# Performance work log

Measured on AMD Instinct MI355X. Metric: run time of the kernel, lower is better.

Reference implementation:

```python
import math
import jax
import jax.numpy as jnp
from jax import lax

D_MODEL = 2048
BATCH = 4
SEQ = 8192
DEPTH = 2

GRID_W = 64
CTX_LEN = 256
HEAD_DIM = 128
ROPE_THETA = 10000.0

WA_HEADS = 8
WA_KV_HEADS = 2
WINDOW = 128
WA_BLOCK = 128

DF_HEADS = 8
DF_QK_DIM = 64
DF_V_DIM = 2 * DF_QK_DIM
DF_Q_BLOCK = 128

DN_HEADS = 8
DN_DK = 128
DN_DV = 128
DN_CONV = 3
DN_CHUNK = 64

D_FF = 5632
FFN_CONV = 3

LN_EPS = 1e-6
RMS_EPS = 1e-6
DEEPNORM_ALPHA = (2 * DEPTH) ** 0.25
DEEPNORM_BETA = (8 * DEPTH) ** -0.25

WA_Q = WA_HEADS * HEAD_DIM
WA_KV = WA_KV_HEADS * HEAD_DIM
DF_QK = DF_HEADS * 2 * DF_QK_DIM
DF_V = DF_HEADS * DF_V_DIM
DN_QK = DN_HEADS * DN_DK
DN_V = DN_HEADS * DN_DV
DN_QKV = 2 * DN_QK + DN_V
IN_SPLITS = (WA_Q, WA_KV, WA_KV, DF_QK, DF_QK, DF_V, DN_QKV, DN_V, 2 * DN_HEADS, 2 * DN_HEADS, 3 * D_MODEL)
IN_WIDTH = sum(IN_SPLITS)

f32 = jnp.float32


def layer_norm(x, g=None, b=None):
    xf = x.astype(f32)
    mu = jnp.mean(xf, axis=-1, keepdims=True)
    var = jnp.mean(jnp.square(xf - mu), axis=-1, keepdims=True)
    y = (xf - mu) * lax.rsqrt(var + LN_EPS)
    if g is not None:
        y = y * g.astype(f32) + b.astype(f32)
    return y.astype(x.dtype)


def rms_norm(x, w):
    xf = x.astype(f32)
    return xf * lax.rsqrt(jnp.mean(jnp.square(xf), axis=-1, keepdims=True) + RMS_EPS) * w.astype(f32)


def l2_normalize(x):
    return x * lax.rsqrt(jnp.sum(jnp.square(x), axis=-1, keepdims=True) + 1e-6)


def ada_ln(x, shift, scale):
    return layer_norm(x) * (1 + scale[:, None]) + shift[:, None]


def dwconv_centred(x, w, b=None):
    k = w.shape[0]
    pad = k // 2
    n = x.shape[1]
    xp = jnp.pad(x, ((0, 0), (pad, pad), (0, 0)))
    y = xp[:, 0:n] * w[0]
    for i in range(1, k):
        y = y + xp[:, i:i + n] * w[i]
    return y if b is None else y + b


def axial_rope_tables(n, dim):
    rows = n // GRID_W
    row = jnp.repeat(jnp.arange(rows, dtype=f32), GRID_W)
    col = jnp.tile(jnp.arange(GRID_W, dtype=f32), rows)
    axis_dim = dim // 2
    inv_freq = ROPE_THETA ** (-jnp.arange(0, axis_dim, 2, dtype=f32) / axis_dim)
    ang_r = row[:, None] * inv_freq[None]
    ang_c = col[:, None] * inv_freq[None]
    ang = jnp.concatenate([ang_r, ang_r, ang_c, ang_c], axis=-1)
    return jnp.cos(ang), jnp.sin(ang)


def apply_axial_rope(x, cos, sin):
    x1, x2, x3, x4 = jnp.split(x.astype(f32), 4, axis=-1)
    rot = jnp.concatenate([-x2, x1, -x4, x3], axis=-1)
    return (x.astype(f32) * cos[:, None, :] + rot * sin[:, None, :]).astype(x.dtype)


def _in_split(p):
    offs, acc = [], 0
    for w in IN_SPLITS[:-1]:
        acc += w
        offs.append(acc)
    return jnp.split(p, offs, axis=-1)


def window_sink_attention(q, k, v, ck, cv, sink):
    bsz, n, h, d = q.shape
    g = h // WA_KV_HEADS
    nb = n // WA_BLOCK
    scale = d ** -0.5
    qb = q.reshape(bsz, nb, WA_BLOCK, WA_KV_HEADS, g, d)

    def band(t):
        tp = jnp.pad(t, ((0, 0), (WA_BLOCK, WA_BLOCK), (0, 0), (0, 0)))
        tp = tp.reshape(bsz, nb + 2, WA_BLOCK, WA_KV_HEADS, d)
        return jnp.concatenate([tp[:, :-2], tp[:, 1:-1], tp[:, 2:]], axis=2)

    kb, vb = band(k), band(v)
    s_loc = jnp.einsum('bnqkgd,bnjkd->bnkgqj', qb, kb).astype(f32) * scale
    qpos = jnp.arange(nb)[:, None] * WA_BLOCK + jnp.arange(WA_BLOCK)[None]
    kpos = jnp.arange(nb)[:, None] * WA_BLOCK - WA_BLOCK + jnp.arange(3 * WA_BLOCK)[None]
    kp = kpos[:, None, :]
    valid = (kp >= 0) & (kp < n) & (jnp.abs(kp - qpos[:, :, None]) <= WINDOW)
    s_loc = jnp.where(valid[None, :, None, None], s_loc, -jnp.inf)
    s_ctx = jnp.einsum('bnqkgd,bjkd->bnkgqj', qb, ck).astype(f32) * scale
    sink_b = sink.astype(f32).reshape(WA_KV_HEADS, g)[None, None, :, :, None, None]
    m = jnp.maximum(jnp.maximum(s_loc.max(-1, keepdims=True), s_ctx.max(-1, keepdims=True)), sink_b)
    p_loc = jnp.exp(s_loc - m)
    p_ctx = jnp.exp(s_ctx - m)
    inv_den = 1.0 / (p_loc.sum(-1, keepdims=True) + p_ctx.sum(-1, keepdims=True) + jnp.exp(sink_b - m))
    o = (jnp.einsum('bnkgqj,bnjkd->bnqkgd', p_loc * inv_den, vb.astype(f32))
         + jnp.einsum('bnkgqj,bjkd->bnqkgd', p_ctx * inv_den, cv.astype(f32)))
    return o.reshape(bsz, n, h * d)


def ctx_sink_attention(q, k, v, sink):
    bsz, L, h, d = q.shape
    g = h // WA_KV_HEADS
    qg = q.reshape(bsz, L, WA_KV_HEADS, g, d)
    s = jnp.einsum('bqkgd,bjkd->bkgqj', qg, k).astype(f32) * d ** -0.5
    sink_b = sink.astype(f32).reshape(WA_KV_HEADS, g)[None, :, :, None, None]
    m = jnp.maximum(s.max(-1, keepdims=True), sink_b)
    p = jnp.exp(s - m)
    p = p / (p.sum(-1, keepdims=True) + jnp.exp(sink_b - m))
    return jnp.einsum('bkgqj,bjkd->bqkgd', p, v.astype(f32)).reshape(bsz, L, h * d)


def diff_attend(q1, q2, k1, k2, v, lam):
    scale = q1.shape[-1] ** -0.5
    s1 = jnp.einsum('bqhd,bkhd->bhqk', q1, k1).astype(f32) * scale
    s2 = jnp.einsum('bqhd,bkhd->bhqk', q2, k2).astype(f32) * scale
    w = jax.nn.softmax(s1, axis=-1) - lam * jax.nn.softmax(s2, axis=-1)
    return jnp.einsum('bhqk,bkhd->bqhd', w, v.astype(f32))


def diff_attention_blocks(q1, q2, k1, k2, v, lam):
    bsz, n, h, dq = q1.shape
    nb = n // DF_Q_BLOCK

    def blocks(t):
        return jnp.moveaxis(t.reshape(bsz, nb, DF_Q_BLOCK, h, dq), 1, 0)

    o = lax.map(lambda qq: diff_attend(qq[0], qq[1], k1, k2, v, lam), (blocks(q1), blocks(q2)))
    return jnp.moveaxis(o, 0, 1).reshape(bsz, n, h, v.shape[-1])


def diff_post(o, subln, lam_init):
    bsz, n = o.shape[:2]
    return (rms_norm(o, subln) * (1.0 - lam_init)).reshape(bsz, n, DF_V)


def gdn_prep(qkv, conv_w):
    qkv = jax.nn.silu(dwconv_centred(qkv, conv_w)).astype(f32)
    q, k, v = jnp.split(qkv, [DN_QK, 2 * DN_QK], axis=-1)
    bsz, n = q.shape[:2]
    q = l2_normalize(q.reshape(bsz, n, DN_HEADS, DN_DK)) * DN_DK ** -0.5
    k = l2_normalize(k.reshape(bsz, n, DN_HEADS, DN_DK))
    v = v.reshape(bsz, n, DN_HEADS, DN_DV)
    return q, k, v


def gdn_gates(a, b, a_log, dt_bias):
    bsz, n = a.shape[:2]
    a = a.astype(f32).reshape(bsz, n, 2, DN_HEADS)
    b = b.astype(f32).reshape(bsz, n, 2, DN_HEADS)
    g = -jnp.exp(a_log.astype(f32)) * jax.nn.softplus(a + dt_bias.astype(f32))
    return g, jax.nn.sigmoid(b)


def gated_delta_chunked(q, k, v, g, beta, s0, want_out):
    bsz, n, h, dk = k.shape
    dv = v.shape[-1]
    c = DN_CHUNK
    nc = n // c

    def chunks(t):
        return jnp.moveaxis(t.reshape((bsz, nc, c) + t.shape[2:]), 2, 3)

    qc, kc, vc, gc, bc = chunks(q), chunks(k), chunks(v), chunks(g), chunks(beta)
    gcum = jnp.cumsum(gc, axis=-1)
    tril = jnp.tril(jnp.ones((c, c), bool))
    tril_strict = jnp.tril(jnp.ones((c, c), bool), -1)
    decay = jnp.where(tril, jnp.exp(jnp.minimum(gcum[..., :, None] - gcum[..., None, :], 0.0)), 0.0)
    kb = kc * bc[..., None]
    m_low = jnp.where(tril_strict, jnp.einsum('bnhid,bnhjd->bnhij', kb, kc) * decay, 0.0)
    a_mat = m_low + jnp.eye(c, dtype=f32)
    rhs = jnp.concatenate([vc * bc[..., None], kb * jnp.exp(gcum)[..., None]], axis=-1)
    sol = lax.linalg.triangular_solve(a_mat, rhs, left_side=True, lower=True, unit_diagonal=True)
    u, w = sol[..., :dv], sol[..., dv:]
    kdec = kc * jnp.exp(gcum[..., -1:] - gcum)[..., None]
    glast = jnp.exp(gcum[..., -1])
    xs = (u, w, kdec, glast)
    if want_out:
        attn = jnp.einsum('bnhid,bnhjd->bnhij', qc, kc) * decay
        qg = qc * jnp.exp(gcum)[..., None]
        xs = xs + (attn, qg)
    xs = tuple(jnp.moveaxis(t, 1, 0) for t in xs)

    def step(s, inp):
        u_i, w_i, kdec_i, gl_i = inp[:4]
        v_new = u_i - jnp.einsum('bhcd,bhde->bhce', w_i, s)
        s_new = s * gl_i[..., None, None] + jnp.einsum('bhcd,bhce->bhde', kdec_i, v_new)
        o_i = None
        if want_out:
            attn_i, qg_i = inp[4:]
            o_i = jnp.einsum('bhcd,bhde->bhce', qg_i, s) + jnp.einsum('bhij,bhje->bhie', attn_i, v_new)
        return s_new, o_i

    s_final, o = lax.scan(step, s0, xs)
    if not want_out:
        return None, s_final
    o = jnp.moveaxis(jnp.moveaxis(o, 0, 1), 2, 3).reshape(bsz, n, h, dv)
    return o, s_final


def gdn_bidirectional(q, k, v, g, beta, s0, want_out):
    o_f, s_f = gated_delta_chunked(q, k, v, g[:, :, 0], beta[:, :, 0], s0[0], want_out)
    flip = lambda t: jnp.flip(t, axis=1)
    o_b, s_b = gated_delta_chunked(flip(q), flip(k), flip(v), flip(g[:, :, 1]), flip(beta[:, :, 1]), s0[1], want_out)
    o = o_f + flip(o_b) if want_out else None
    return o, (s_f, s_b)


def gdn_output(o, z, w):
    bsz, n = z.shape[:2]
    zf = z.astype(f32).reshape(bsz, n, DN_HEADS, DN_DV)
    return (rms_norm(o, w) * jax.nn.silu(zf)).reshape(bsz, n, DN_V)


def merge_branches(ya, yb, yc, gates, w_pa, w_pb, w_pc, w_o):
    dt = w_o.dtype
    ga, gb, gc = jnp.split(jax.nn.sigmoid(gates.astype(f32)), 3, axis=-1)
    m = ga * (ya.astype(dt) @ w_pa) + gb * (yb.astype(dt) @ w_pb) + gc * (yc.astype(dt) @ w_pc)
    return m.astype(dt) @ w_o

# ... rest of the reference not shown
```

## Files before the change

kernel.hip:

```cpp
#include <hip/hip_runtime.h>
#include <cstdio>
#include <cstdint>
#include <cmath>
namespace pg8 {
#define PG8_LAS __attribute__((address_space(3)))
typedef unsigned short bf16_t;
typedef short bf16x8 __attribute__((ext_vector_type(8)));
typedef float f32x4 __attribute__((ext_vector_type(4)));
typedef unsigned u32x4 __attribute__((ext_vector_type(4)));
constexpr int BM = 256, BK = 64, HALF = 128, HTB = HALF * BK * 2  , STAGE_BYTES = 8 * HTB, NXCD = 8, WGM = 8;

__host__ __device__ __forceinline__ int lds_byte(int r, int c) { const int st = (r >> 4) * 2 + (c >> 5), rr = r & 15, cc = c & 31, ob = rr * 64 + cc * 2; return st * 1024 + (ob ^ (((ob >> 9) & 1) << 5)); }
__host__ __device__ __forceinline__ void stage_rc(int b, int& R, int& C) { const int st = b / 1024, sb = b % 1024, swz = sb ^ (((sb >> 9) & 1) << 5); R = (st >> 1) * 16 + swz / 64; C = (st & 1) * 32 + (swz % 64) / 2; }
__host__ __device__ __forceinline__ int perm32(int rho) { const int n = rho >> 4, i = rho & 15; return 8 * (i >> 2) + 4 * n + (i & 3); }

struct Unit { int pm, pn; };
struct Gemm { const bf16_t* A; const bf16_t* Bt; int M, N, K, lda; };

struct StaticOrder {
    int nM, nN, nwg, G, c;
    __host__ __device__ void init(int M, int N, int G_, int c_) { nM = M / BM; nN = N / BM; nwg = nM * nN; G = G_; c = c_; }
    __host__ __device__ bool next(int i, Unit& u) const {
        const long L = (long)i * G + c; if (L >= nwg) return false;
        int wgid = (int)L; { const int q = nwg / NXCD, r = nwg % NXCD, xcd = wgid % NXCD, off = wgid / NXCD; wgid = (xcd < r ? xcd * (q + 1) : r * (q + 1) + (xcd - r) * q) + off; }
        const int nig = WGM * nN, gid = wgid / nig, fm = gid * WGM, gsz = (nM - fm) < WGM ? (nM - fm) : WGM;
        u.pm = fm + ((wgid % nig) % gsz); u.pn = (wgid % nig) / gsz; return true;
    }
    __device__ __forceinline__ void a_ready(const Unit&) const {}
    __device__ __forceinline__ void done(const Unit&) const {}
};

__device__ __forceinline__ unsigned cvt_pk_bf16(float lo, float hi) { unsigned r; asm volatile("v_cvt_pk_bf16_f32 %0, %1, %2" : "=v"(r) : "v"(lo), "v"(hi)); return r; }
__device__ __forceinline__ float bf_lo(unsigned w) { return __uint_as_float(w << 16); }
__device__ __forceinline__ float bf_hi(unsigned w) { return __uint_as_float(w & 0xffff0000u); }
__device__ __forceinline__ float sigm(float x) { return 1.0f / (1.0f + __expf(-x)); }

struct EpiF32 {
    static constexpr bool PERM = false, AFTER_DRAIN = false;
    float* C; int ldc;
    __device__ __forceinline__ void operator()(const f32x4 (&acc)[2][2][4][2], const Unit& u, int wr, int wc, int fr, int fq) const {
        const int row0 = u.pm * BM + wr * 64 + fr, col0 = u.pn * BM + wc * 32 + 4 * fq;
#pragma unroll
        for (int ai = 0; ai < 2; ++ai)
#pragma unroll
            for (int m = 0; m < 4; ++m) { float* rowp = C + (size_t)(row0 + ai * HALF + m * 16) * ldc + col0;
#pragma unroll
                for (int bj = 0; bj < 2; ++bj)
#pragma unroll
                    for (int n = 0; n < 2; ++n) *(f32x4*)(rowp + bj * HALF + n * 16) = acc[ai][bj][m][n]; }
    }
};
struct EpiBf16 {
    static constexpr bool PERM = true, AFTER_DRAIN = false;
    bf16_t* O; int ldc;
    __device__ __forceinline__ void operator()(const f32x4 (&acc)[2][2][4][2], const Unit& u, int wr, int wc, int fr, int fq) const {
        const int row0 = u.pm * BM + wr * 64 + fr, col0 = u.pn * BM + wc * 32 + 8 * fq;
#pragma unroll
        for (int ai = 0; ai < 2; ++ai)
#pragma unroll
            for (int m = 0; m < 4; ++m) { bf16_t* rowp = O + (size_t)(row0 + ai * HALF + m * 16) * ldc + col0;
#pragma unroll
                for (int bj = 0; bj < 2; ++bj) { const f32x4 v0 = acc[ai][bj][m][0], v1 = acc[ai][bj][m][1];
                    u32x4 w; w.x = cvt_pk_bf16(v0[0], v0[1]); w.y = cvt_pk_bf16(v0[2], v0[3]); w.z = cvt_pk_bf16(v1[0], v1[1]); w.w = cvt_pk_bf16(v1[2], v1[3]);
// ... 445 lines not shown
    constexpr int NVC = DFF / 8, NRB = HR / 32;
    for (int idx = gt; idx < NRB * NVC; idx += NT) {
        const int rbk = idx / NVC, vc = idx - rbk * NVC, r0 = rbk * 32, tp0 = r0 % RB;
        const bool first_start = (tp0 == 0 || tp0 == CTXL), last_end = (tp0 + 31 == CTXL - 1 || tp0 + 31 == RB - 1);
        const int ca = vc * 8, cbk = DFF + vc * 8;
        float wa[3][8], wb[3][8], ba[8], bb[8];
#pragma unroll
        for (int t = 0; t < 3; ++t) {
#pragma unroll
            for (int k = 0; k < 8; ++k) { wa[t][k] = cw[t * NUP + ca + k]; wb[t][k] = cw[t * NUP + cbk + k]; } }
#pragma unroll
        for (int k = 0; k < 8; ++k) { ba[k] = cb[ca + k]; bb[k] = cb[cbk + k]; }
        const u32x4 z4 = (u32x4){0u, 0u, 0u, 0u};
        u32x4 pa = z4, pb = z4, qa, qb, na, nb;
        if (!first_start) { pa = *(const u32x4*)(U + (size_t)(r0 - 1) * NUP + ca); pb = *(const u32x4*)(U + (size_t)(r0 - 1) * NUP + cbk); }
        qa = *(const u32x4*)(U + (size_t)r0 * NUP + ca); qb = *(const u32x4*)(U + (size_t)r0 * NUP + cbk);
        for (int r = 0; r < 32; ++r) {
            if (r == 31 && last_end) { na = z4; nb = z4; } else { na = *(const u32x4*)(U + (size_t)(r0 + r + 1) * NUP + ca); nb = *(const u32x4*)(U + (size_t)(r0 + r + 1) * NUP + cbk); }
            float o[8];
#pragma unroll
            for (int k = 0; k < 4; ++k) {
                const unsigned a0 = pa[k], a1 = qa[k], a2 = na[k], b0 = pb[k], b1 = qb[k], b2 = nb[k];
                const float xa0 = wa[0][2 * k] * bf_lo(a0) + wa[1][2 * k] * bf_lo(a1) + wa[2][2 * k] * bf_lo(a2) + ba[2 * k];
                const float xa1 = wa[0][2 * k + 1] * bf_hi(a0) + wa[1][2 * k + 1] * bf_hi(a1) + wa[2][2 * k + 1] * bf_hi(a2) + ba[2 * k + 1];
                const float xb0 = wb[0][2 * k] * bf_lo(b0) + wb[1][2 * k] * bf_lo(b1) + wb[2][2 * k] * bf_lo(b2) + bb[2 * k];
                const float xb1 = wb[0][2 * k + 1] * bf_hi(b0) + wb[1][2 * k + 1] * bf_hi(b1) + wb[2][2 * k + 1] * bf_hi(b2) + bb[2 * k + 1];
                o[2 * k] = silu_f(xa0) * xb0; o[2 * k + 1] = silu_f(xa1) * xb1; }
            u32x4 w; w.x = cvt_pk_bf16(o[0], o[1]); w.y = cvt_pk_bf16(o[2], o[3]); w.z = cvt_pk_bf16(o[4], o[5]); w.w = cvt_pk_bf16(o[6], o[7]);
            *(u32x4*)(ACT + (size_t)(r0 + r) * DFF + vc * 8) = w;
            pa = qa; pb = qb; qa = na; qb = nb;
        }
    }
}
template <int DQK>
__device__ __forceinline__ void attn_core(LAS unsigned char* lds, const bf16_t* Qrow, int kc0, const bf16_t* K0, const bf16_t* V0, int n0, const bf16_t* K1, const bf16_t* V1, int n1,
                                          bool mask1, int qpos, int k1pos0, f32x16 (&oT)[4], float& mref, float& lsum) {
    const int tid = tid_opaque(), lane = tid & 63, r32 = lane & 31, hi = lane >> 5;
    bf16x8 qf[DQK / 16];
#pragma unroll
    for (int d0 = 0; d0 < DQK / 16; ++d0) qf[d0] = *(const bf16x8*)(Qrow + d0 * 16 + hi * 8);
    const int srow = tid >> 4, sch = tid & 15;
    const size_t goff0 = (size_t)srow * LDP + sch * 8, goff1 = goff0 + (size_t)32 * LDP;
    const int kl0 = sch * 1024 + ((srow ^ sch) << 4), kl1 = kl0 + 512;
    const int vl0 = ((sch >> 2) * 8 + (srow >> 3)) * 512 + (srow & 7) * 64 + (sch & 3) * 16, vl1 = vl0 + 4 * 512;
    const int nt = n0 + n1;
    const int vbase = (4 * hi + ((lane & 15) >> 2)) * 64 + ((lane >> 4) & 1) * 32 + (lane & 3) * 8;
    u32x4 sk0, sk1, sv0, sv1;
    { const bf16_t* kp = (n0 > 0) ? K0 : K1; const bf16_t* vp = (n0 > 0) ? V0 : V1;
      sk0 = *(const u32x4*)(kp + goff0); sk1 = *(const u32x4*)(kp + goff1); sv0 = *(const u32x4*)(vp + goff0); sv1 = *(const u32x4*)(vp + goff1);
      *(LAS u32x4*)(lds + kl0) = sk0; *(LAS u32x4*)(lds + kl1) = sk1; *(LAS u32x4*)(lds + 32768 + vl0) = sv0; *(LAS u32x4*)(lds + 32768 + vl1) = sv1; }
    __syncthreads();
    for (int t = 0; t < nt; ++t) {
        const int b = t & 1; const bool more = (t + 1 < nt);
        if (more) { const int tn = t + 1; const bf16_t* kp = (tn < n0) ? K0 + (size_t)tn * 64 * LDP : K1 + (size_t)(tn - n0) * 64 * LDP; const bf16_t* vp = (tn < n0) ? V0 + (size_t)tn * 64 * LDP : V1 + (size_t)(tn - n0) * 64 * LDP;
            sk0 = *(const u32x4*)(kp + goff0); sk1 = *(const u32x4*)(kp + goff1); sv0 = *(const u32x4*)(vp + goff0); sv1 = *(const u32x4*)(vp + goff1); }
        LAS const unsigned char* Kb = lds + b * 16384; LAS const unsigned char* Vb = lds + 32768 + b * 16384;
        f32x16 p0, p1;
#pragma unroll
        for (int r = 0; r < 16; ++r) { p0[r] = 0.f; p1[r] = 0.f; }
#pragma unroll
        for (int d0 = 0; d0 < DQK / 16; ++d0) { const int c = (kc0 >> 3) + 2 * d0 + hi; const int off = c * 1024 + ((r32 ^ c) << 4);
            const bf16x8 a0 = *(LAS const bf16x8*)(Kb + off), a1 = *(LAS const bf16x8*)(Kb + off + 512);
            p0 = MFMA32(a0, qf[d0], p0); p1 = MFMA32(a1, qf[d0], p1); }
        if (mask1 && t >= n0) { const int kb = k1pos0 + (t - n0) * 64 + 4 * hi - qpos;
#pragma unroll
            for (int r = 0; r < 16; ++r) { const int dl = kb + (r & 3) + 8 * (r >> 2); if (dl > 128 || dl < -128) p0[r] = -INFINITY; if (dl + 32 > 128 || dl + 32 < -128) p1[r] = -INFINITY; } }
        float tm = fmaxf(p0[0], p1[0]);
#pragma unroll
        for (int r = 1; r < 16; ++r) tm = fmaxf(tm, fmaxf(p0[r], p1[r]));
        tm = fmaxf(tm, __shfl_xor(tm, 32));
        if (__any(tm > mref + 8.0f)) { const float mn = fmaxf(mref, tm); const float al = __builtin_amdgcn_exp2f(mref - mn);
#pragma unroll
            for (int q = 0; q < 4; ++q) oT[q] = oT[q] * al;
            lsum *= al; mref = mn; }
        float rs = 0.f;
#pragma unroll
        for (int r = 0; r < 16; ++r) { p0[r] = __builtin_amdgcn_exp2f(p0[r] - mref); p1[r] = __builtin_amdgcn_exp2f(p1[r] - mref); rs += p0[r] + p1[r]; }
        lsum += rs;
        bf16x8 pw[4];
        pw[0] = pack8(p0[0], p0[1], p0[2], p0[3], p0[4], p0[5], p0[6], p0[7]); pw[1] = pack8(p0[8], p0[9], p0[10], p0[11], p0[12], p0[13], p0[14], p0[15]);
        pw[2] = pack8(p1[0], p1[1], p1[2], p1[3], p1[4], p1[5], p1[6], p1[7]); pw[3] = pack8(p1[8], p1[9], p1[10], p1[11], p1[12], p1[13], p1[14], p1[15]);
#pragma unroll
        for (int q = 0; q < 4; ++q)
#pragma unroll
            for (int ks = 0; ks < 4; ++ks) { LAS const unsigned char* vp = Vb + (q * 8 + 2 * ks) * 512 + vbase; const s16x4 lo = lds_tr(vp), hh = lds_tr(vp + 512);
                const bf16x8 vf = (bf16x8){lo[0], lo[1], lo[2], lo[3], hh[0], hh[1], hh[2], hh[3]};
                oT[q] = MFMA32(vf, pw[ks], oT[q]); }
        if (more) { LAS unsigned char* Kn = lds + (b ^ 1) * 16384; LAS unsigned char* Vn = lds + 32768 + (b ^ 1) * 16384;
            *(LAS u32x4*)(Kn + kl0) = sk0; *(LAS u32x4*)(Kn + kl1) = sk1; *(LAS u32x4*)(Vn + vl0) = sv0; *(LAS u32x4*)(Vn + vl1) = sv1; }
        __syncthreads();
    }
}
__device__ __forceinline__ void attn_store(bf16_t* orow, const f32x16 (&o)[4], int hi) {
#pragma unroll
    for (int q = 0; q < 4; ++q)
#pragma unroll
        for (int g = 0; g < 4; ++g) { u32x2 w; w.x = cvt_pk_bf16(o[q][4 * g], o[q][4 * g + 1]); w.y = cvt_pk_bf16(o[q][4 * g + 2], o[q][4 * g + 3]); *(u32x2*)(orow + 32 * q + 8 * g + 4 * hi) = w; }
}
__device__ __forceinline__ void attnA_unit(const Args& A, LAS unsigned char* lds, int l, int bl, int nb, int pr, bool ctxq, bool dry) {
    const int tid = tid_opaque(), lane = tid & 63, r32 = lane & 31, hi = lane >> 5, wave = __builtin_amdgcn_readfirstlane(tid >> 6);
    bf16_t* P = (bf16_t*)(A.ws + WS_P);
    const int head = 2 * pr + (wave >> 2), kvh = pr >> 1, qloc = nb * 128 + 32 * (wave & 3) + r32;
    const size_t brow = (size_t)bl * RB;
    const size_t qrow = brow + (ctxq ? 0 : CTXL) + qloc;
    const bf16_t* Kc = P + brow * LDP + C_KA + kvh * 128; const bf16_t* Vc = P + brow * LDP + C_VA + kvh * 128;
    int ks = 128 * (nb - 1), ke = 128 * (nb + 2); if (ks < 0) ks = 0; if (ke > SEQ) ke = SEQ;
    const int n1 = ctxq ? 0 : (ke - ks) / 64;
    f32x16 oT[4];
#pragma unroll
    for (int q = 0; q < 4; ++q)
#pragma unroll
        for (int r = 0; r < 16; ++r) oT[q][r] = 0.f;
    float mref = -INFINITY, lsum = 0.f;
    attn_core<128>(lds, P + qrow * LDP + C_QA + head * 128, 0, Kc, Vc, 4, Kc + (size_t)(CTXL + ks) * LDP, Vc + (size_t)(CTXL + ks) * LDP, n1, true, qloc, ks, oT, mref, lsum);
    const float sk = A.in[I_SINK][l * 8 + head] * LOG2E;
    const float mf = fmaxf(mref, sk), sc = __builtin_amdgcn_exp2f(mref - mf);
    lsum += __shfl_xor(lsum, 32);
    const float f = sc / (lsum * sc + __builtin_amdgcn_exp2f(sk - mf));
#pragma unroll
    for (int q = 0; q < 4; ++q) oT[q] = oT[q] * f;
    attn_store(dry ? (bf16_t*)(A.ws + WS_TRASH) + tid * 128 : P + qrow * LDP + C_QA + head * 128, oT, hi);
}
__device__ __forceinline__ void attnB_unit(const Args& A, LAS unsigned char* lds, int l, int bl, int h, int qb, bool ctxq, bool dry) {
    const int tid = tid_opaque(), lane = tid & 63, r32 = lane & 31, hi = lane >> 5, wave = __builtin_amdgcn_readfirstlane(tid >> 6);
    bf16_t* P = (bf16_t*)(A.ws + WS_P);
    const int sub = wave >> 2;
    const size_t brow = (size_t)bl * RB;
    const size_t qrow = brow + (ctxq ? 0 : CTXL) + qb * 128 + 32 * (wave & 3) + r32;
    const bf16_t* Kc = P + brow * LDP + C_KD + h * 128; const bf16_t* Vc = P + brow * LDP + C_VD + h * 128;
    f32x16 oT[4];
#pragma unroll
    for (int q = 0; q < 4; ++q)
#pragma unroll
        for (int r = 0; r < 16; ++r) oT[q][r] = 0.f;
    float mref = -INFINITY, lsum = 0.f;
    attn_core<64>(lds, P + qrow * LDP + C_QD + h * 128 + sub * 64, sub * 64, Kc, Vc, ctxq ? 4 : NCH, Kc, Vc, 0, false, 0, 0, oT, mref, lsum);
    lsum += __shfl_xor(lsum, 32);
    const float inv = 1.0f / lsum;
    LAS float* xch = (LAS float*)lds + (wave & 3) * 4096;
    if (sub == 1) {
#pragma unroll
        for (int q = 0; q < 4; ++q)
#pragma unroll
            for (int r = 0; r < 16; ++r) xch[(q * 16 + r) * 64 + lane] = oT[q][r] * inv;
    }
    __syncthreads();
    if (sub == 0) {
        const float lam = ((const float*)(A.ws + WS_LAM))[2 * l], post = ((const float*)(A.ws + WS_LAM))[2 * l + 1];
        float ss = 0.f;
#pragma unroll
        for (int q = 0; q < 4; ++q)
#pragma unroll
            for (int r = 0; r < 16; ++r) { const float v = oT[q][r] * inv - lam * xch[(q * 16 + r) * 64 + lane]; oT[q][r] = v; ss += v * v; }
        ss += __shfl_xor(ss, 32);
        const float rn = post / sqrtf(ss * (1.0f / 128.0f) + 1e-6f);
        const float* sw = A.in[I_SUBLN] + l * 128;
#pragma unroll
        for (int q = 0; q < 4; ++q)
#pragma unroll
            for (int r = 0; r < 16; ++r) oT[q][r] *= rn * sw[32 * q + 8 * (r >> 2) + 4 * hi + (r & 3)];
        attn_store(dry ? (bf16_t*)(A.ws + WS_TRASH) + tid * 128 : P + qrow * LDP + C_QD + h * 128, oT, hi);
    }
    __syncthreads();
}
__device__ __forceinline__ void ph_attention(const Args& A, LAS unsigned char* lds, int l, int half, int it, bool dry) {
    const int tid = tid_opaque();
    unsigned* ctr = (unsigned*)(A.ws + WS_CTL) + CW_Q + 64 * (2 * it + (dry ? 1 : 0));
    volatile LAS int* qw = (volatile LAS int*)(lds + LDSCTL_OFF + 64);
    constexpr int NB_ = HB * 8 * 64, NA_ = HB * 64 * 4, NBC_ = HB * 8 * 2, NAC_ = HB * 2 * 4;
    const int ntot = NB_ + NA_ + (l == 0 ? NBC_ + NAC_ : 0);
    for (;;) {
        if (tid == 0) *qw = (int)__hip_atomic_fetch_add(ctr, 1u, __ATOMIC_RELAXED, __HIP_MEMORY_SCOPE_AGENT);
        __syncthreads();
        int u = *qw;
        __syncthreads();
        if (u >= ntot) break;
        if (u < NB_) { attnB_unit(A, lds, l, u >> 9, (u >> 6) & 7, u & 63, false, dry); continue; } u -= NB_;
        if (u < NA_) { attnA_unit(A, lds, l, u >> 8, (u >> 2) & 63, u & 3, false, dry); continue; } u -= NA_;
        if (u < NBC_) { attnB_unit(A, lds, l, u >> 4, (u >> 1) & 7, u & 1, true, dry); continue; } u -= NBC_;
        attnA_unit(A, lds, l, u >> 3, (u >> 2) & 1, u & 3, true, dry);
    }
}
constexpr int GL_QN = 0, GL_KN = 17408, GL_RHS = 34816, GL_MM = 100352, GL_GC = 117760, GL_BETA = 118016, GL_EG = 118272, GL_DK = 118528, GPITCH = 272;
__device__ __forceinline__ void gdn_intra_unit(const Args& A, LAS unsigned char* lds, int l, int bl, int ch, int h, int d) {
    const int tid_ = tid_opaque();
    const int tid = tid_, lane = tid & 63, r32 = lane & 31, hi = lane >> 5, wave = __builtin_amdgcn_readfirstlane(tid >> 6);
    const bf16_t* P = (const bf16_t*)(A.ws + WS_P); const float* AB = (const float*)(A.ws + WS_AB);
// ... 257 lines not shown
    extern __shared__ __attribute__((aligned(16))) unsigned char lds_raw[];
    LAS unsigned char* lds = (LAS unsigned char*)lds_raw;
    volatile LAS unsigned* MISC = (volatile LAS unsigned*)(lds + LDSCTL_OFF + 320);
    for (int u = threadIdx.x; u < (LDS_BYTES - LDSCTL_OFF) / 4; u += NTHR) ((LAS unsigned*)(lds + LDSCTL_OFF))[u] = 0u;
    __syncthreads();
    const int lo = A.ph_lo, hi = A.ph_hi, G = gridDim.x, bid = blockIdx.x;
    unsigned char* ws = A.ws;
    XcdBarrier bar; bar.bar = (unsigned*)(ws + WS_CTL) + CW_BAR; bar.x = 0; bar.st = nullptr;
    if (hi - lo > 1) bar = xcd_barrier_post((unsigned*)(ws + WS_CTL) + CW_BAR, MISC + 8);
#ifndef PHMASK
#define PHMASK 0x7fff
#endif
#ifndef DUP_MASK
#define DUP_MASK 0
#endif
#define RUNK(k, id, ...) do { if (((PHMASK >> (k)) & 1) && lo <= (id) && (id) < hi) { \
    if ((DUP_MASK >> (k)) & 1) { dry = true; __VA_ARGS__; xcd_barrier(bar); dry = false; } \
    __VA_ARGS__; if ((id) + 1 < hi) xcd_barrier(bar); } } while (0)
    bool dry = false;
    bf16_t* H = (bf16_t*)(ws + WS_H); bf16_t* P = (bf16_t*)(ws + WS_P);
    RUNK(14, 0, { ph_prologue(A, lds); __syncthreads(); ph_weights(A, lds, 0); });
    for (int it = 0; it < 4; ++it) {
        const int l = it >> 1, half = it & 1, base = 1 + 14 * it;
        if (it == 2) RUNK(0, base + 0, { ph_weights(A, lds, 1); });
        RUNK(1, base + 1, { ph_adaln(A, l, half); });
        RUNK(2, base + 2, {
            pg8::Gemm g{H, (const bf16_t*)(ws + WS_WIN), HR, NWIN, 2048, 2048}; pg8::StaticOrder S; S.init(HR, NWIN, G, bid);
            pg8::EpiInProj E{P, LDP, (float*)(ws + WS_AB), (const float*)(ws + WS_ROPEA), (const float*)(ws + WS_ROPED), A.in[I_ALOG] + l * 16, A.in[I_DTB] + l * 16, 0.08838834764831845f * LOG2E, 0.125f * LOG2E};
            pg8::gemm_phase<pg8::EpiInProj, pg8::StaticOrder, true, true>(lds, g, S, E); });
        RUNK(3, base + 3, { ph_gdn_intra(A, lds, l); });
        RUNK(4, base + 4, { if (bid < HB * 8 * 2) gdn_scan_unit(A, lds, bid >> 4, (bid >> 1) & 7, bid & 1); ph_attention(A, lds, l, half, it, dry); });
        RUNK(5, base + 5, { ph_gdn_post(A, l, dry); });
        RUNK(7, base + 7, {
            pg8::StaticOrder S; S.init(HR, 2048, G, bid); float* TOT = (float*)(ws + WS_TOT); bf16_t* Mo = (bf16_t*)(ws + WS_M);
            { pg8::Gemm g{P + C_QA, (const bf16_t*)(ws + WS_WPA), HR, 2048, 1024, LDP}; pg8::EpiMerge<0> E{P + C_G, LDP, TOT, Mo, 2048}; pg8::gemm_phase<pg8::EpiMerge<0>, pg8::StaticOrder, true, true>(lds, g, S, E); }
            { pg8::Gemm g{P + C_QD, (const bf16_t*)(ws + WS_WPB), HR, 2048, 1024, LDP}; pg8::EpiMerge<1> E{P + C_G + 2048, LDP, TOT, Mo, 2048}; pg8::gemm_phase<pg8::EpiMerge<1>, pg8::StaticOrder, true, true>(lds, g, S, E); }
            { pg8::Gemm g{P + C_Z, (const bf16_t*)(ws + WS_WPC), HR, 2048, 1024, LDP}; pg8::EpiMerge<2> E{P + C_G + 4096, LDP, TOT, Mo, 2048}; pg8::gemm_phase<pg8::EpiMerge<2>, pg8::StaticOrder, true, true>(lds, g, S, E); } });
        RUNK(8, base + 8, {
            pg8::Gemm g{(const bf16_t*)(ws + WS_M), (const bf16_t*)(ws + WS_WO), HR, 2048, 2048, 2048}; pg8::StaticOrder S; S.init(HR, 2048, G, bid);
            pg8::EpiF32 E{(float*)(ws + WS_OX), 2048}; pg8::gemm_phase<pg8::EpiF32, pg8::StaticOrder, true, true>(lds, g, S, E); });
        RUNK(9, base + 9, { ph_resln<true>(A, l, half, (const float*)(ws + WS_OX), 2, A.in[I_LN1G] + l * DM, A.in[I_LN1B] + l * DM, dry); });
        RUNK(10, base + 10, {
            pg8::Gemm g{H, (const bf16_t*)(ws + WS_WUP), HR, NUP, 2048, 2048}; pg8::StaticOrder S; S.init(HR, NUP, G, bid);
            pg8::EpiBf16 E{(bf16_t*)(ws + WS_U), NUP}; pg8::gemm_phase<pg8::EpiBf16, pg8::StaticOrder, true, true>(lds, g, S, E); });
        RUNK(11, base + 11, { ph_convact(A, l); });
        RUNK(12, base + 12, {
            pg8::Gemm g{(const bf16_t*)(ws + WS_ACT), (const bf16_t*)(ws + WS_WDN), HR, 2048, DFF, DFF}; pg8::StaticOrder S; S.init(HR, 2048, G, bid);
            pg8::EpiF32 E{(float*)(ws + WS_FX), 2048}; pg8::gemm_phase<pg8::EpiF32, pg8::StaticOrder, true, true>(lds, g, S, E); });
        RUNK(13, base + 13, { ph_resln<false>(A, l, half, (const float*)(ws + WS_FX), 5, A.in[I_LN2G] + l * DM, A.in[I_LN2B] + l * DM, dry); });
    }
#undef RUNK
}

#ifndef MK_ONE_LAUNCH
#define MK_ONE_LAUNCH 1
#endif
extern "C" void kernel_launch(void* const* d_in, const int* in_sizes, int n_in, void* d_out, int out_size, void* d_ws, size_t ws_size, hipStream_t stream) {
    static int grid = 0;
    if (grid == 0) {
        if (n_in != 29 || out_size != NBATCH * SEQ * DM || ws_size < WS_END) { fprintf(stderr, "kernel_launch: unexpected problem (n_in %d, out %d, ws %zu < %zu)\n", n_in, out_size, ws_size, (size_t)WS_END); grid = -1; return; }
        int dev = 0, cus = 0, per_cu = 0;
        if (hipGetDevice(&dev) != hipSuccess || hipDeviceGetAttribute(&cus, hipDeviceAttributeMultiprocessorCount, dev) != hipSuccess) { grid = -1; return; }
        if (hipFuncSetAttribute((const void*)fwd, hipFuncAttributeMaxDynamicSharedMemorySize, LDS_BYTES) != hipSuccess) { fprintf(stderr, "kernel_launch: hipFuncSetAttribute failed\n"); grid = -1; return; }
        if (hipOccupancyMaxActiveBlocksPerMultiprocessor(&per_cu, (const void*)fwd, NTHR, LDS_BYTES) != hipSuccess || per_cu < 1) fprintf(stderr, "kernel_launch: occupancy query reports %d\n", per_cu);
        (void)hipGetLastError();
        grid = cus > 256 ? 256 : cus;
    }
    if (grid < 0) return;
    (void)hipMemsetAsync((char*)d_ws + WS_CTL, 0, CTL_ZERO_BYTES, stream);
    Args a{};
    for (int i = 0; i < 29; ++i) a.in[i] = (const float*)d_in[i];
    a.out = (float*)d_out; a.ws = (unsigned char*)d_ws;
#if MK_ONE_LAUNCH
    a.ph_lo = 0; a.ph_hi = NPH;
    hipLaunchKernelGGL(fwd, dim3(grid), dim3(NTHR), LDS_BYTES, stream, a);
#else
    for (int id = 0; id < NPH; ++id) { if (phase_is_noop(id)) continue; a.ph_lo = id; a.ph_hi = id + 1; hipLaunchKernelGGL(fwd, dim3(grid), dim3(NTHR), LDS_BYTES, stream, a); }
#endif
}
```

Measured before the change: 19.20 ms.

## Pipeline attention K/V via direct-to-LDS loads and skip context rows in last-layer GEMMs

The attention core now uses global_load_lds DMA to stage K and V tiles straight into LDS instead of going through registers. It prefetches K two tiles ahead, computes the next tile's QK scores while the current PV runs, and interleaves V transposed reads with MFMAs under scheduling barriers. Max and sum reductions use v_max3 and permlane32 swaps. In the last layer, the post-mix GEMMs use a new tile order that covers only latent row tiles and skips the context rows, whose output is unused there. This adds register pressure and complexity, and the fixed row-tile mapping assumes a particular row layout.

```diff
diff --git a/kernel.hip b/kernel.hip
--- a/kernel.hip
+++ b/kernel.hip
@@ -29,6 +29,11 @@
     __device__ __forceinline__ void a_ready(const Unit&) const {}
     __device__ __forceinline__ void done(const Unit&) const {}
 };
+struct LatentOrder : StaticOrder {
+    __host__ __device__ void init(int N, int G_, int c_) { StaticOrder::init(64 * BM, N, G_, c_); }
+    __host__ __device__ bool next(int i, Unit& u) const { if (!StaticOrder::next(i, u)) return false; u.pm += 1 + (u.pm >= 32 ? 1 : 0); return true; }
+};
+
 
 __device__ __forceinline__ unsigned cvt_pk_bf16(float lo, float hi) { unsigned r; asm volatile("v_cvt_pk_bf16_f32 %0, %1, %2" : "=v"(r) : "v"(lo), "v"(hi)); return r; }
 __device__ __forceinline__ float bf_lo(unsigned w) { return __uint_as_float(w << 16); }
@@ -540,64 +545,89 @@
         }
     }
 }
+__device__ __forceinline__ float max3f(float a, float b, float c) { float r; asm("v_max3_f32 %0, %1, %2, %3" : "=v"(r) : "v"(a), "v"(b), "v"(c)); return r; }
+__device__ __forceinline__ float xhalf_max(float m) { auto rr = __builtin_amdgcn_permlane32_swap(__float_as_uint(m), __float_as_uint(m), false, false); float r; asm("v_max_f32_e32 %0, %1, %2" : "=v"(r) : "v"(__uint_as_float(rr[0])), "v"(__uint_as_float(rr[1]))); return r; }
+__device__ __forceinline__ float xhalf_sum(float m) { auto rr = __builtin_amdgcn_permlane32_swap(__float_as_uint(m), __float_as_uint(m), false, false); return __uint_as_float(rr[0]) + __uint_as_float(rr[1]); }
 template <int DQK>
 __device__ __forceinline__ void attn_core(LAS unsigned char* lds, const bf16_t* Qrow, int kc0, const bf16_t* K0, const bf16_t* V0, int n0, const bf16_t* K1, const bf16_t* V1, int n1,
                                           bool mask1, int qpos, int k1pos0, f32x16 (&oT)[4], float& mref, float& lsum) {
-    const int tid = tid_opaque(), lane = tid & 63, r32 = lane & 31, hi = lane >> 5;
+    const int tid = tid_opaque(), lane = tid & 63, r32 = lane & 31, hi = lane >> 5, wave = __builtin_amdgcn_readfirstlane(tid >> 6);
     bf16x8 qf[DQK / 16];
 #pragma unroll
     for (int d0 = 0; d0 < DQK / 16; ++d0) qf[d0] = *(const bf16x8*)(Qrow + d0 * 16 + hi * 8);
-    const int srow = tid >> 4, sch = tid & 15;
-    const size_t goff0 = (size_t)srow * LDP + sch * 8, goff1 = goff0 + (size_t)32 * LDP;
-    const int kl0 = sch * 1024 + ((srow ^ sch) << 4), kl1 = kl0 + 512;
-    const int vl0 = ((sch >> 2) * 8 + (srow >> 3)) * 512 + (srow & 7) * 64 + (sch & 3) * 16, vl1 = vl0 + 4 * 512;
+    const int c0 = 2 * wave, c1 = 2 * wave + 1;
+    const size_t kg0 = (size_t)(lane ^ c0) * LDP + c0 * 8, kg1 = (size_t)(lane ^ c1) * LDP + c1 * 8;
+    const size_t vg0 = (size_t)(16 * (c0 & 3) + (lane >> 2)) * LDP + (4 * (c0 >> 2) + (lane & 3)) * 8, vg1 = (size_t)(16 * (c1 & 3) + (lane >> 2)) * LDP + (4 * (c1 >> 2) + (lane & 3)) * 8;
+    const int vd0 = 32768 + ((c0 >> 2) * 8 + 2 * (c0 & 3)) * 512, vd1 = 32768 + ((c1 >> 2) * 8 + 2 * (c1 & 3)) * 512;
+#define AT_DMA_K(t, b) do { const bf16_t* kp_ = ((t) < n0) ? K0 + (size_t)(t) * 64 * LDP : K1 + (size_t)((t) - n0) * 64 * LDP; \
+        __builtin_amdgcn_global_load_lds((const unsigned*)(kp_ + kg0), (LAS unsigned*)(lds + (b) * 16384 + c0 * 1024), 16, 0, 0); \
+        __builtin_amdgcn_global_load_lds((const unsigned*)(kp_ + kg1), (LAS unsigned*)(lds + (b) * 16384 + c1 * 1024), 16, 0, 0); } while (0)
+#define AT_DMA_V(t, b) do { const bf16_t* vp_ = ((t) < n0) ? V0 + (size_t)(t) * 64 * LDP : V1 + (size_t)((t) - n0) * 64 * LDP; \
+        __builtin_amdgcn_global_load_lds((const unsigned*)(vp_ + vg0), (LAS unsigned*)(lds + (b) * 16384 + vd0), 16, 0, 0); \
+        __builtin_amdgcn_global_load_lds((const unsigned*)(vp_ + vg1), (LAS unsigned*)(lds + (b) * 16384 + vd1), 16, 0, 0); } while (0)
     const int nt = n0 + n1;
-    const int vbase = (4 * hi + ((lane & 15) >> 2)) * 64 + ((lane >> 4) & 1) * 32 + (lane & 3) * 8;
-    u32x4 sk0, sk1, sv0, sv1;
-    { const bf16_t* kp = (n0 > 0) ? K0 : K1; const bf16_t* vp = (n0 > 0) ? V0 : V1;
-      sk0 = *(const u32x4*)(kp + goff0); sk1 = *(const u32x4*)(kp + goff1); sv0 = *(const u32x4*)(vp + goff0); sv1 = *(const u32x4*)(vp + goff1);
-      *(LAS u32x4*)(lds + kl0) = sk0; *(LAS u32x4*)(lds + kl1) = sk1; *(LAS u32x4*)(lds + 32768 + vl0) = sv0; *(LAS u32x4*)(lds + 32768 + vl1) = sv1; }
+    const int vbase = 32768 + (4 * hi + ((lane & 15) >> 2)) * 64 + ((lane >> 4) & 1) * 32 + (lane & 3) * 8;
+#define AT_KLD(kb) do { kbo = (kb); if (DQK == 64) { _Pragma("unroll") for (int d0 = 0; d0 < 4; ++d0) { const int c_ = (kc0 >> 3) + 2 * d0 + hi; const int off_ = kbo + c_ * 1024 + ((r32 ^ c_) << 4); \
+            kf[2 * d0] = *(LAS const bf16x8*)(lds + off_); kf[2 * d0 + 1] = *(LAS const bf16x8*)(lds + off_ + 512); } } } while (0)
+#define AT_QK(P0, P1) do { _Pragma("unroll") for (int r_ = 0; r_ < 16; ++r_) { P0[r_] = 0.f; P1[r_] = 0.f; } \
+        if (DQK == 64) { _Pragma("unroll") for (int d0 = 0; d0 < 4; ++d0) { P0 = MFMA32(kf[2 * d0], qf[d0], P0); P1 = MFMA32(kf[2 * d0 + 1], qf[d0], P1); } } \
+        else { _Pragma("unroll") for (int d0 = 0; d0 < DQK / 16; ++d0) { const int c_ = (kc0 >> 3) + 2 * d0 + hi; const int off_ = kbo + c_ * 1024 + ((r32 ^ c_) << 4); \
+            const bf16x8 a0_ = *(LAS const bf16x8*)(lds + off_), a1_ = *(LAS const bf16x8*)(lds + off_ + 512); P0 = MFMA32(a0_, qf[d0], P0); P1 = MFMA32(a1_, qf[d0], P1); } } } while (0)
+    bf16x8 kf[8]; int kbo = 0;
+    f32x16 pc0, pc1;
+    AT_DMA_K(0, 0); AT_DMA_V(0, 0); if (nt > 1) AT_DMA_K(1, 1);
+    asm volatile("s_waitcnt vmcnt(0)" ::: "memory"); __syncthreads();
+    AT_KLD(0); AT_QK(pc0, pc1);
     __syncthreads();
     for (int t = 0; t < nt; ++t) {
-        const int b = t & 1; const bool more = (t + 1 < nt);
-        if (more) { const int tn = t + 1; const bf16_t* kp = (tn < n0) ? K0 + (size_t)tn * 64 * LDP : K1 + (size_t)(tn - n0) * 64 * LDP; const bf16_t* vp = (tn < n0) ? V0 + (size_t)tn * 64 * LDP : V1 + (size_t)(tn - n0) * 64 * LDP;
-            sk0 = *(const u32x4*)(kp + goff0); sk1 = *(const u32x4*)(kp + goff1); sv0 = *(const u32x4*)(vp + goff0); sv1 = *(const u32x4*)(vp + goff1); }
-        LAS const unsigned char* Kb = lds + b * 16384; LAS const unsigned char* Vb = lds + 32768 + b * 16384;
-        f32x16 p0, p1;
-#pragma unroll
-        for (int r = 0; r < 16; ++r) { p0[r] = 0.f; p1[r] = 0.f; }
-#pragma unroll
-        for (int d0 = 0; d0 < DQK / 16; ++d0) { const int c = (kc0 >> 3) + 2 * d0 + hi; const int off = c * 1024 + ((r32 ^ c) << 4);
-            const bf16x8 a0 = *(LAS const bf16x8*)(Kb + off), a1 = *(LAS const bf16x8*)(Kb + off + 512);
-            p0 = MFMA32(a0, qf[d0], p0); p1 = MFMA32(a1, qf[d0], p1); }
+        const int b = t & 1; const bool more1 = (t + 1 < nt), more2 = (t + 2 < nt);
+        if (more2) AT_DMA_K(t + 2, b);
+        if (more1) AT_DMA_V(t + 1, b ^ 1);
+        if (more1) { AT_KLD((b ^ 1) * 16384); }
         if (mask1 && t >= n0) { const int kb = k1pos0 + (t - n0) * 64 + 4 * hi - qpos;
 #pragma unroll
-            for (int r = 0; r < 16; ++r) { const int dl = kb + (r & 3) + 8 * (r >> 2); if (dl > 128 || dl < -128) p0[r] = -INFINITY; if (dl + 32 > 128 || dl + 32 < -128) p1[r] = -INFINITY; } }
-        float tm = fmaxf(p0[0], p1[0]);
-#pragma unroll
-        for (int r = 1; r < 16; ++r) tm = fmaxf(tm, fmaxf(p0[r], p1[r]));
-        tm = fmaxf(tm, __shfl_xor(tm, 32));
+            for (int r = 0; r < 16; ++r) { const int dl = kb + (r & 3) + 8 * (r >> 2); if (dl > 128 || dl < -128) pc0[r] = -INFINITY; if (dl + 32 > 128 || dl + 32 < -128) pc1[r] = -INFINITY; } }
+        float tm = max3f(pc0[0], pc1[0], pc0[1]), tm2 = max3f(pc1[1], pc0[2], pc1[2]);
+#pragma unroll
+        for (int r = 3; r < 15; r += 2) { tm = max3f(tm, pc0[r], pc1[r]); tm2 = max3f(tm2, pc0[r + 1], pc1[r + 1]); }
+        tm = max3f(tm, pc0[15], pc1[15]); tm = max3f(tm, tm2, tm2);
+        tm = xhalf_max(tm);
         if (__any(tm > mref + 8.0f)) { const float mn = fmaxf(mref, tm); const float al = __builtin_amdgcn_exp2f(mref - mn);
 #pragma unroll
             for (int q = 0; q < 4; ++q) oT[q] = oT[q] * al;
             lsum *= al; mref = mn; }
         float rs = 0.f;
 #pragma unroll
-        for (int r = 0; r < 16; ++r) { p0[r] = __builtin_amdgcn_exp2f(p0[r] - mref); p1[r] = __builtin_amdgcn_exp2f(p1[r] - mref); rs += p0[r] + p1[r]; }
+        for (int r = 0; r < 16; ++r) { pc0[r] = __builtin_amdgcn_exp2f(pc0[r] - mref); pc1[r] = __builtin_amdgcn_exp2f(pc1[r] - mref); rs += pc0[r] + pc1[r]; }
         lsum += rs;
         bf16x8 pw[4];
-        pw[0] = pack8(p0[0], p0[1], p0[2], p0[3], p0[4], p0[5], p0[6], p0[7]); pw[1] = pack8(p0[8], p0[9], p0[10], p0[11], p0[12], p0[13], p0[14], p0[15]);
-        pw[2] = pack8(p1[0], p1[1], p1[2], p1[3], p1[4], p1[5], p1[6], p1[7]); pw[3] = pack8(p1[8], p1[9], p1[10], p1[11], p1[12], p1[13], p1[14], p1[15]);
-#pragma unroll
-        for (int q = 0; q < 4; ++q)
-#pragma unroll
-            for (int ks = 0; ks < 4; ++ks) { LAS const unsigned char* vp = Vb + (q * 8 + 2 * ks) * 512 + vbase; const s16x4 lo = lds_tr(vp), hh = lds_tr(vp + 512);
-                const bf16x8 vf = (bf16x8){lo[0], lo[1], lo[2], lo[3], hh[0], hh[1], hh[2], hh[3]};
-                oT[q] = MFMA32(vf, pw[ks], oT[q]); }
-        if (more) { LAS unsigned char* Kn = lds + (b ^ 1) * 16384; LAS unsigned char* Vn = lds + 32768 + (b ^ 1) * 16384;
-            *(LAS u32x4*)(Kn + kl0) = sk0; *(LAS u32x4*)(Kn + kl1) = sk1; *(LAS u32x4*)(Vn + vl0) = sv0; *(LAS u32x4*)(Vn + vl1) = sv1; }
+        pw[0] = pack8(pc0[0], pc0[1], pc0[2], pc0[3], pc0[4], pc0[5], pc0[6], pc0[7]); pw[1] = pack8(pc0[8], pc0[9], pc0[10], pc0[11], pc0[12], pc0[13], pc0[14], pc0[15]);
+        pw[2] = pack8(pc1[0], pc1[1], pc1[2], pc1[3], pc1[4], pc1[5], pc1[6], pc1[7]); pw[3] = pack8(pc1[8], pc1[9], pc1[10], pc1[11], pc1[12], pc1[13], pc1[14], pc1[15]);
+        LAS const unsigned char* vt = lds + b * 16384 + vbase;
+        s16x4 va[4], vc[4];
+#define AT_VRD(dst, g) do { LAS const unsigned char* p_ = vt + (((g) >> 1) * 8 + 4 * ((g) & 1)) * 512; dst[0] = lds_tr(p_); dst[1] = lds_tr(p_ + 512); dst[2] = lds_tr(p_ + 1024); dst[3] = lds_tr(p_ + 1536); } while (0)
+#define AT_PV(src, g) do { oT[(g) >> 1] = MFMA32(((bf16x8){src[0][0], src[0][1], src[0][2], src[0][3], src[1][0], src[1][1], src[1][2], src[1][3]}), pw[2 * ((g) & 1)], oT[(g) >> 1]); \
+        oT[(g) >> 1] = MFMA32(((bf16x8){src[2][0], src[2][1], src[2][2], src[2][3], src[3][0], src[3][1], src[3][2], src[3][3]}), pw[2 * ((g) & 1) + 1], oT[(g) >> 1]); } while (0)
+        AT_VRD(va, 0);
+        if (more1) { AT_QK(pc0, pc1); }
+        __builtin_amdgcn_sched_barrier(0);
+        AT_VRD(vc, 1); __builtin_amdgcn_sched_barrier(0); AT_PV(va, 0); __builtin_amdgcn_sched_barrier(0);
+        AT_VRD(va, 2); __builtin_amdgcn_sched_barrier(0); AT_PV(vc, 1); __builtin_amdgcn_sched_barrier(0);
+        AT_VRD(vc, 3); __builtin_amdgcn_sched_barrier(0); AT_PV(va, 2); __builtin_amdgcn_sched_barrier(0);
+        AT_VRD(va, 4); __builtin_amdgcn_sched_barrier(0); AT_PV(vc, 3); __builtin_amdgcn_sched_barrier(0);
+        AT_VRD(vc, 5); __builtin_amdgcn_sched_barrier(0); AT_PV(va, 4); __builtin_amdgcn_sched_barrier(0);
+        AT_VRD(va, 6); __builtin_amdgcn_sched_barrier(0); AT_PV(vc, 5); __builtin_amdgcn_sched_barrier(0);
+        AT_VRD(vc, 7); __builtin_amdgcn_sched_barrier(0); AT_PV(va, 6); __builtin_amdgcn_sched_barrier(0);
+        AT_PV(vc, 7);
+#undef AT_VRD
+#undef AT_PV
+        asm volatile("s_waitcnt vmcnt(0)" ::: "memory");
         __syncthreads();
     }
+#undef AT_DMA_K
+#undef AT_DMA_V
+#undef AT_QK
+#undef AT_KLD
 }
 __device__ __forceinline__ void attn_store(bf16_t* orow, const f32x16 (&o)[4], int hi) {
 #pragma unroll
@@ -623,7 +653,7 @@
     attn_core<128>(lds, P + qrow * LDP + C_QA + head * 128, 0, Kc, Vc, 4, Kc + (size_t)(CTXL + ks) * LDP, Vc + (size_t)(CTXL + ks) * LDP, n1, true, qloc, ks, oT, mref, lsum);
     const float sk = A.in[I_SINK][l * 8 + head] * LOG2E;
     const float mf = fmaxf(mref, sk), sc = __builtin_amdgcn_exp2f(mref - mf);
-    lsum += __shfl_xor(lsum, 32);
+    lsum = xhalf_sum(lsum);
     const float f = sc / (lsum * sc + __builtin_amdgcn_exp2f(sk - mf));
 #pragma unroll
     for (int q = 0; q < 4; ++q) oT[q] = oT[q] * f;
@@ -643,7 +673,7 @@
         for (int r = 0; r < 16; ++r) oT[q][r] = 0.f;
     float mref = -INFINITY, lsum = 0.f;
     attn_core<64>(lds, P + qrow * LDP + C_QD + h * 128 + sub * 64, sub * 64, Kc, Vc, ctxq ? 4 : NCH, Kc, Vc, 0, false, 0, 0, oT, mref, lsum);
-    lsum += __shfl_xor(lsum, 32);
+    lsum = xhalf_sum(lsum);
     const float inv = 1.0f / lsum;
     LAS float* xch = (LAS float*)lds + (wave & 3) * 4096;
     if (sub == 1) {
@@ -660,7 +690,7 @@
         for (int q = 0; q < 4; ++q)
 #pragma unroll
             for (int r = 0; r < 16; ++r) { const float v = oT[q][r] * inv - lam * xch[(q * 16 + r) * 64 + lane]; oT[q][r] = v; ss += v * v; }
-        ss += __shfl_xor(ss, 32);
+        ss = xhalf_sum(ss);
         const float rn = post / sqrtf(ss * (1.0f / 128.0f) + 1e-6f);
         const float* sw = A.in[I_SUBLN] + l * 128;
 #pragma unroll
@@ -984,21 +1014,28 @@
         RUNK(4, base + 4, { if (bid < HB * 8 * 2) gdn_scan_unit(A, lds, bid >> 4, (bid >> 1) & 7, bid & 1); ph_attention(A, lds, l, half, it, dry); });
         RUNK(5, base + 5, { ph_gdn_post(A, l, dry); });
         RUNK(7, base + 7, {
-            pg8::StaticOrder S; S.init(HR, 2048, G, bid); float* TOT = (float*)(ws + WS_TOT); bf16_t* Mo = (bf16_t*)(ws + WS_M);
-            { pg8::Gemm g{P + C_QA, (const bf16_t*)(ws + WS_WPA), HR, 2048, 1024, LDP}; pg8::EpiMerge<0> E{P + C_G, LDP, TOT, Mo, 2048}; pg8::gemm_phase<pg8::EpiMerge<0>, pg8::StaticOrder, true, true>(lds, g, S, E); }
-            { pg8::Gemm g{P + C_QD, (const bf16_t*)(ws + WS_WPB), HR, 2048, 1024, LDP}; pg8::EpiMerge<1> E{P + C_G + 2048, LDP, TOT, Mo, 2048}; pg8::gemm_phase<pg8::EpiMerge<1>, pg8::StaticOrder, true, true>(lds, g, S, E); }
-            { pg8::Gemm g{P + C_Z, (const bf16_t*)(ws + WS_WPC), HR, 2048, 1024, LDP}; pg8::EpiMerge<2> E{P + C_G + 4096, LDP, TOT, Mo, 2048}; pg8::gemm_phase<pg8::EpiMerge<2>, pg8::StaticOrder, true, true>(lds, g, S, E); } });
+            float* TOT = (float*)(ws + WS_TOT); bf16_t* Mo = (bf16_t*)(ws + WS_M);
+            pg8::Gemm ga{P + C_QA, (const bf16_t*)(ws + WS_WPA), HR, 2048, 1024, LDP}; pg8::EpiMerge<0> Ea{P + C_G, LDP, TOT, Mo, 2048};
+            pg8::Gemm gb{P + C_QD, (const bf16_t*)(ws + WS_WPB), HR, 2048, 1024, LDP}; pg8::EpiMerge<1> Eb{P + C_G + 2048, LDP, TOT, Mo, 2048};
+            pg8::Gemm gc{P + C_Z, (const bf16_t*)(ws + WS_WPC), HR, 2048, 1024, LDP}; pg8::EpiMerge<2> Ec{P + C_G + 4096, LDP, TOT, Mo, 2048};
+            if (l == 0) { pg8::StaticOrder S; S.init(HR, 2048, G, bid);
+                pg8::gemm_phase<pg8::EpiMerge<0>, pg8::StaticOrder, true, true>(lds, ga, S, Ea); pg8::gemm_phase<pg8::EpiMerge<1>, pg8::StaticOrder, true, true>(lds, gb, S, Eb); pg8::gemm_phase<pg8::EpiMerge<2>, pg8::StaticOrder, true, true>(lds, gc, S, Ec); }
+            else { pg8::LatentOrder S; S.init(2048, G, bid);
+                pg8::gemm_phase<pg8::EpiMerge<0>, pg8::LatentOrder, true, true>(lds, ga, S, Ea); pg8::gemm_phase<pg8::EpiMerge<1>, pg8::LatentOrder, true, true>(lds, gb, S, Eb); pg8::gemm_phase<pg8::EpiMerge<2>, pg8::LatentOrder, true, true>(lds, gc, S, Ec); } });
         RUNK(8, base + 8, {
-            pg8::Gemm g{(const bf16_t*)(ws + WS_M), (const bf16_t*)(ws + WS_WO), HR, 2048, 2048, 2048}; pg8::StaticOrder S; S.init(HR, 2048, G, bid);
-            pg8::EpiF32 E{(float*)(ws + WS_OX), 2048}; pg8::gemm_phase<pg8::EpiF32, pg8::StaticOrder, true, true>(lds, g, S, E); });
+            pg8::Gemm g{(const bf16_t*)(ws + WS_M), (const bf16_t*)(ws + WS_WO), HR, 2048, 2048, 2048}; pg8::EpiF32 E{(float*)(ws + WS_OX), 2048};
+            if (l == 0) { pg8::StaticOrder S; S.init(HR, 2048, G, bid); pg8::gemm_phase<pg8::EpiF32, pg8::StaticOrder, true, true>(lds, g, S, E); }
+            else { pg8::LatentOrder S; S.init(2048, G, bid); pg8::gemm_phase<pg8::EpiF32, pg8::LatentOrder, true, true>(lds, g, S, E); } });
         RUNK(9, base + 9, { ph_resln<true>(A, l, half, (const float*)(ws + WS_OX), 2, A.in[I_LN1G] + l * DM, A.in[I_LN1B] + l * DM, dry); });
         RUNK(10, base + 10, {
-            pg8::Gemm g{H, (const bf16_t*)(ws + WS_WUP), HR, NUP, 2048, 2048}; pg8::StaticOrder S; S.init(HR, NUP, G, bid);
-            pg8::EpiBf16 E{(bf16_t*)(ws + WS_U), NUP}; pg8::gemm_phase<pg8::EpiBf16, pg8::StaticOrder, true, true>(lds, g, S, E); });
+            pg8::Gemm g{H, (const bf16_t*)(ws + WS_WUP), HR, NUP, 2048, 2048}; pg8::EpiBf16 E{(bf16_t*)(ws + WS_U), NUP};
+            if (l == 0) { pg8::StaticOrder S; S.init(HR, NUP, G, bid); pg8::gemm_phase<pg8::EpiBf16, pg8::StaticOrder, true, true>(lds, g, S, E); }
+            else { pg8::LatentOrder S; S.init(NUP, G, bid); pg8::gemm_phase<pg8::EpiBf16, pg8::LatentOrder, true, true>(lds, g, S, E); } });
         RUNK(11, base + 11, { ph_convact(A, l); });
         RUNK(12, base + 12, {
-            pg8::Gemm g{(const bf16_t*)(ws + WS_ACT), (const bf16_t*)(ws + WS_WDN), HR, 2048, DFF, DFF}; pg8::StaticOrder S; S.init(HR, 2048, G, bid);
-            pg8::EpiF32 E{(float*)(ws + WS_FX), 2048}; pg8::gemm_phase<pg8::EpiF32, pg8::StaticOrder, true, true>(lds, g, S, E); });
+            pg8::Gemm g{(const bf16_t*)(ws + WS_ACT), (const bf16_t*)(ws + WS_WDN), HR, 2048, DFF, DFF}; pg8::EpiF32 E{(float*)(ws + WS_FX), 2048};
+            if (l == 0) { pg8::StaticOrder S; S.init(HR, 2048, G, bid); pg8::gemm_phase<pg8::EpiF32, pg8::StaticOrder, true, true>(lds, g, S, E); }
+            else { pg8::LatentOrder S; S.init(2048, G, bid); pg8::gemm_phase<pg8::EpiF32, pg8::LatentOrder, true, true>(lds, g, S, E); } });
         RUNK(13, base + 13, { ph_resln<false>(A, l, half, (const float*)(ws + WS_FX), 5, A.in[I_LN2G] + l * DM, A.in[I_LN2B] + l * DM, dry); });
     }
 #undef RUNK
```

Result: faster. 17.76 ms (-7.5%).
